# Optimization experiments

Measured on AMD Instinct MI355X. Metric: run time of the kernel, lower is better.

Reference implementation:

```python
"""Two layers of a hybrid causal decoder trunk with parallel gated token mixers.

Each layer:
  h  = x + RMSNorm_post( W_out( sum_b sigmoid(g_b(xn)) * P_b(mixer_b(xn)) ) ),  xn = RMSNorm_pre(x)
       mixers (all fed from ONE combined input projection of xn):
         A: MoBA block-sparse attention (blocks of 256, top-3 past blocks + own causal block, rotary)
         B: GLA chunked linear attention with low-rank data-dependent gated state
         C: Conformer convolution module (GLU -> causal depthwise conv(31) -> LayerNorm -> swish)
  x' = h + RMSNorm_post( W_down( relu(W_up RMSNorm_pre(h))^2 ) )
Inputs: x (BATCH, SEQ, D_MODEL) float32, positions (BATCH, SEQ) int32, per-layer weights stacked on a
leading DEPTH axis. Output: (BATCH, SEQ, D_MODEL).
"""
import jax, jax.numpy as jnp
from jax import lax

D_MODEL = 1024
BATCH = 8
SEQ = 2048
DEPTH = 2

MOBA_HEADS = 8
MOBA_HEAD_DIM = D_MODEL // 16
MOBA_WIDTH = MOBA_HEADS * MOBA_HEAD_DIM
MOBA_BLOCK = 256
MOBA_TOPK = 3
MOBA_Q_CHUNK = 64
ROPE_THETA = 10000.0
GLA_HEADS = 4
GLA_DK = D_MODEL // 16
GLA_DV = D_MODEL // 8
GLA_KW = GLA_HEADS * GLA_DK
GLA_VW = GLA_HEADS * GLA_DV
GLA_RANK = 16
GLA_TEMP = 16.0
GLA_CHUNK = 64
CONV_CH = D_MODEL // 2
CONV_WIDTH = 31
D_FF = 4 * D_MODEL
N_BRANCH = 3
EPS = 1e-6
NEG = -1e30
IN_SIZES = (MOBA_WIDTH, MOBA_WIDTH, MOBA_WIDTH,
            GLA_KW, GLA_KW, GLA_VW, GLA_RANK, GLA_VW,
            CONV_CH, CONV_CH,
            N_BRANCH * D_MODEL)
IN_WIDTH = sum(IN_SIZES)


def rms_norm(x, g):
    xf = x.astype(jnp.float32)
    y = xf * lax.rsqrt(jnp.mean(xf * xf, axis=-1, keepdims=True) + EPS)
    return (y * g.astype(jnp.float32)).astype(x.dtype)


def layer_norm(x, g, b):
    xf = x.astype(jnp.float32)
    mu = jnp.mean(xf, axis=-1, keepdims=True)
    var = jnp.mean(jnp.square(xf - mu), axis=-1, keepdims=True)
    y = (xf - mu) * lax.rsqrt(var + EPS)
    return (y * g.astype(jnp.float32) + b.astype(jnp.float32)).astype(x.dtype)


def rope_tables(positions):
    half = MOBA_HEAD_DIM // 2
    inv_freq = ROPE_THETA ** (-jnp.arange(half, dtype=jnp.float32) / half)
    ang = positions.astype(jnp.float32)[..., None] * inv_freq
    return jnp.cos(ang)[:, :, None, :], jnp.sin(ang)[:, :, None, :]


def apply_rope(x, cos, sin):
    xf = x.astype(jnp.float32)
    x1, x2 = jnp.split(xf, 2, axis=-1)
    return jnp.concatenate([x1 * cos - x2 * sin, x2 * cos + x1 * sin], axis=-1).astype(x.dtype)


def gather_blocks(blocks, idx):
    return jax.vmap(jax.vmap(lambda t, i: t[i]))(blocks, idx)


def moba_attention(q, k, v):
    B, H, S, Dh = q.shape
    nb = -(-S // MOBA_BLOCK)
    pad = nb * MOBA_BLOCK - S
    kb = jnp.pad(k, ((0, 0), (0, 0), (0, pad), (0, 0))).reshape(B, H, nb, MOBA_BLOCK, Dh)
    vb = jnp.pad(v, ((0, 0), (0, 0), (0, pad), (0, 0))).reshape(B, H, nb, MOBA_BLOCK, Dh)
    kmean = jnp.mean(kb.astype(jnp.float32), axis=3)
    gate = jnp.einsum('bhsd,bhnd->bhsn', q.astype(jnp.float32), kmean)
    qblk = jnp.arange(S) // MOBA_BLOCK
    past = jnp.arange(nb)[None, :] < qblk[:, None]
    gate = jnp.where(past, gate, -jnp.inf)
    n_sel = min(MOBA_TOPK, nb)
    _, gidx = lax.top_k(gate, n_sel)
    sel_valid = jnp.arange(n_sel)[None, :] < qblk[:, None]
    scale = Dh ** -0.5
    n_qc = S // MOBA_Q_CHUNK

    def chunk(c):
        start = c * MOBA_Q_CHUNK
        qc = lax.dynamic_slice_in_dim(q, start, MOBA_Q_CHUNK, axis=2)
        idx = lax.dynamic_slice_in_dim(gidx, start, MOBA_Q_CHUNK, axis=2)
        valid = lax.dynamic_slice_in_dim(sel_valid, start, MOBA_Q_CHUNK, axis=0)
        own = start // MOBA_BLOCK
        k_own = lax.dynamic_index_in_dim(kb, own, axis=2, keepdims=False)
        v_own = lax.dynamic_index_in_dim(vb, own, axis=2, keepdims=False)
        qpos = start + jnp.arange(MOBA_Q_CHUNK)
        kpos = own * MOBA_BLOCK + jnp.arange(MOBA_BLOCK)
        s_own = jnp.einsum('bhqd,bhkd->bhqk', qc, k_own).astype(jnp.float32) * scale
        s_own = jnp.where(kpos[None, :] <= qpos[:, None], s_own, NEG)
        scores = [s_own]
        for i in range(n_sel):
            k_g = gather_blocks(kb, idx[..., i])
            s = jnp.einsum('bhqd,bhqkd->bhqk', qc, k_g).astype(jnp.float32) * scale
            scores.append(jnp.where(valid[:, i][:, None], s, NEG))
        p = jax.nn.softmax(jnp.concatenate(scores, axis=-1), axis=-1).astype(v.dtype)
        out = jnp.einsum('bhqk,bhkd->bhqd', p[..., :MOBA_BLOCK], v_own)
        for i in range(n_sel):
            v_g = gather_blocks(vb, idx[..., i])
            p_i = p[..., MOBA_BLOCK * (i + 1):MOBA_BLOCK * (i + 2)]
            out = out + jnp.einsum('bhqk,bhqkd->bhqd', p_i, v_g)
        return out

    out = lax.map(chunk, jnp.arange(n_qc))
    return out.transpose(1, 2, 0, 3, 4).reshape(B, H, S, Dh)


def gla_attention(q, k, v, g):
    B, H, S, dk = q.shape
    dv = v.shape[-1]
    nc = S // GLA_CHUNK

    def to_chunks(t):
        return t.astype(jnp.float32).reshape(B, H, nc, GLA_CHUNK, t.shape[-1]).transpose(2, 0, 1, 3, 4)

    qc, kc, vc, gc = to_chunks(q * (dk ** -0.5)), to_chunks(k), to_chunks(v), to_chunks(g)
    causal = jnp.tril(jnp.ones((GLA_CHUNK, GLA_CHUNK), dtype=bool))[:, :, None]

    def step(state, inp):
        qi, ki, vi, gi = inp
        G = jnp.cumsum(gi, axis=2)
        diff = G[:, :, :, None, :] - G[:, :, None, :, :]
        decay = jnp.exp(jnp.where(causal, diff, -jnp.inf))
        A = jnp.einsum('bhid,bhjd,bhijd->bhij', qi, ki, decay)
        o = jnp.einsum('bhij,bhjv->bhiv', A, vi) + jnp.einsum('bhid,bhdv->bhiv', qi * jnp.exp(G), state)
        G_last = G[:, :, -1:, :]
        k_dec = ki * jnp.exp(G_last - G)
        state = state * jnp.exp(G_last[:, :, 0, :])[..., None] + jnp.einsum('bhjd,bhjv->bhdv', k_dec, vi)
        return state, o

    state0 = jnp.zeros((B, H, dk, dv), jnp.float32)
    _, o = lax.scan(step, state0, (qc, kc, vc, gc))
    return o.transpose(1, 2, 0, 3, 4).reshape(B, H, S, dv)


def conformer_conv(a, gate, w_dw, b_dw, g_ln, b_ln):
    u = a * jax.nn.sigmoid(gate)
    y = lax.conv_general_dilated(u, w_dw[:, None, :].astype(u.dtype), window_strides=(1,),
                                 padding=((CONV_WIDTH - 1, 0),),
                                 dimension_numbers=('NWC', 'WIO', 'NWC'),
                                 feature_group_count=CONV_CH) + b_dw
    return jax.nn.silu(layer_norm(y, g_ln, b_ln))


def hybrid_mixer(xn, cos, sin, w_in, b_gate, w_gla_a2, b_gla_a, g_gla_norm, w_dw, b_dw,
                 g_conv_ln, b_conv_ln, w_moba_o, w_gla_o, w_conv_o, w_mix_out):
    B, S, _ = xn.shape
    z = xn @ w_in
    points, acc = [], 0
    for s in IN_SIZES[:-1]:
        acc += s
        points.append(acc)
    mq, mk, mv, lq, lk, lv, la, lr, ca, cg, gates = jnp.split(z, points, axis=-1)

    def moba_heads(t, rot):
        t = t.reshape(B, S, MOBA_HEADS, MOBA_HEAD_DIM)
        t = apply_rope(t, cos, sin) if rot else t
        return t.transpose(0, 2, 1, 3)
    ya = moba_attention(moba_heads(mq, True), moba_heads(mk, True), moba_heads(mv, False))
    ya = ya.transpose(0, 2, 1, 3).reshape(B, S, MOBA_WIDTH) @ w_moba_o

    logdecay = jax.nn.log_sigmoid((la @ w_gla_a2 + b_gla_a).astype(jnp.float32)) / GLA_TEMP
    def gla_heads(t, d):
        return t.reshape(B, S, GLA_HEADS, d).transpose(0, 2, 1, 3)
    ob = gla_attention(gla_heads(lq, GLA_DK), gla_heads(lk, GLA_DK), gla_heads(lv, GLA_DV),
                       gla_heads(logdecay, GLA_DK))
    ob = ob.transpose(0, 2, 1, 3).astype(xn.dtype)
    ob = rms_norm(ob, g_gla_norm) * jax.nn.silu(lr.reshape(B, S, GLA_HEADS, GLA_DV))
    yb = ob.reshape(B, S, GLA_VW) @ w_gla_o

    yc = conformer_conv(ca, cg, w_dw, b_dw, g_conv_ln, b_conv_ln) @ w_conv_o

    g_a, g_b, g_c = jnp.split(jax.nn.sigmoid(gates + b_gate), N_BRANCH, axis=-1)
    return (g_a * ya + g_b * yb + g_c * yc) @ w_mix_out


def sq_relu_mlp(xn, w_up, w_down):
    return jnp.square(jax.nn.relu(xn @ w_up)) @ w_down


def setup_inputs(seed: int = 0) -> dict:
    key = jax.random.key(seed)
    ks = jax.random.split(key, 24)
    f32 = jnp.float32

    def nrm(k, shape, fan_in):
        return jax.random.normal(k, shape, f32) * (fan_in ** -0.5)

    def gain(k, shape):
        return 1.0 + 0.02 * jax.random.normal(k, shape, f32)

    def bias(k, shape, s):
        return s * jax.random.normal(k, shape, f32)

    L = DEPTH
    return {
        'x': jax.random.normal(ks[0], (BATCH, SEQ, D_MODEL), f32),
        'positions': jnp.broadcast_to(jnp.arange(SEQ, dtype=jnp.int32), (BATCH, SEQ)),
        'g_mix_pre': gain(ks[1], (L, D_MODEL)),
        'w_in': nrm(ks[2], (L, D_MODEL, IN_WIDTH), D_MODEL),
        'b_gate': bias(ks[3], (L, N_BRANCH * D_MODEL), 0.1),
        'w_gla_a2': nrm(ks[4], (L, GLA_RANK, GLA_KW), GLA_RANK),
        'b_gla_a': bias(ks[5], (L, GLA_KW), 0.1),
        'g_gla_norm': gain(ks[6], (L, GLA_DV)),
        'w_dw': nrm(ks[7], (L, CONV_WIDTH, CONV_CH), CONV_WIDTH),
        'b_dw': bias(ks[8], (L, CONV_CH), 0.02),
        'g_conv_ln': gain(ks[9], (L, CONV_CH)),
        'b_conv_ln': bias(ks[10], (L, CONV_CH), 0.02),
        'w_moba_o': nrm(ks[11], (L, MOBA_WIDTH, D_MODEL), MOBA_WIDTH),
        'w_gla_o': nrm(ks[12], (L, GLA_VW, D_MODEL), GLA_VW),
        'w_conv_o': nrm(ks[13], (L, CONV_CH, D_MODEL), CONV_CH),
        'w_mix_out': nrm(ks[14], (L, D_MODEL, D_MODEL), D_MODEL),
        'g_mix_post': gain(ks[15], (L, D_MODEL)),
        'g_mlp_pre': gain(ks[16], (L, D_MODEL)),
        'w_mlp_up': nrm(ks[17], (L, D_MODEL, D_FF), D_MODEL),
        'w_mlp_down': nrm(ks[18], (L, D_FF, D_MODEL), D_FF),
        'g_mlp_post': gain(ks[19], (L, D_MODEL)),
    }


def reference(x, positions, g_mix_pre, w_in, b_gate, w_gla_a2, b_gla_a, g_gla_norm, w_dw, b_dw,
              g_conv_ln, b_conv_ln, w_moba_o, w_gla_o, w_conv_o, w_mix_out, g_mix_post,
              g_mlp_pre, w_mlp_up, w_mlp_down, g_mlp_post):
    cos, sin = rope_tables(positions)
    h = x
    for l in range(DEPTH):
        y = hybrid_mixer(rms_norm(h, g_mix_pre[l]), cos, sin, w_in[l], b_gate[l], w_gla_a2[l],
                         b_gla_a[l], g_gla_norm[l], w_dw[l], b_dw[l], g_conv_ln[l], b_conv_ln[l],
                         w_moba_o[l], w_gla_o[l], w_conv_o[l], w_mix_out[l])
        h = h + rms_norm(y, g_mix_post[l])
        y = sq_relu_mlp(rms_norm(h, g_mlp_pre[l]), w_mlp_up[l], w_mlp_down[l])
        h = h + rms_norm(y, g_mlp_post[l])
    return h
```

## Files before the change

### kernel.hip

```cpp
#include <hip/hip_runtime.h>
#include <hip/hip_cooperative_groups.h>
#include <cstdio>
#include <cstdint>
namespace cg = cooperative_groups;
namespace pg8 {
#define PG8_LAS __attribute__((address_space(3)))
typedef unsigned short bf16_t;
typedef short bf16x8 __attribute__((ext_vector_type(8)));
typedef float f32x4 __attribute__((ext_vector_type(4)));
typedef unsigned u32x4 __attribute__((ext_vector_type(4)));
constexpr int BM = 256, BK = 64, HALF = 128, HTB = HALF * BK * 2  , STAGE_BYTES = 8 * HTB, NXCD = 8, WGM = 8;

__host__ __device__ __forceinline__ int lds_byte(int r, int c) { const int st = (r >> 4) * 2 + (c >> 5), rr = r & 15, cc = c & 31, ob = rr * 64 + cc * 2; return st * 1024 + (ob ^ (((ob >> 9) & 1) << 5)); }
__host__ __device__ __forceinline__ void stage_rc(int b, int& R, int& C) { const int st = b / 1024, sb = b % 1024, swz = sb ^ (((sb >> 9) & 1) << 5); R = (st >> 1) * 16 + swz / 64; C = (st & 1) * 32 + (swz % 64) / 2; }
__host__ __device__ __forceinline__ int perm32(int rho) { const int n = rho >> 4, i = rho & 15; return 8 * (i >> 2) + 4 * n + (i & 3); }

struct Unit { int pm, pn; };
struct Gemm { const bf16_t* A; const bf16_t* Bt; int M, N, K; };

struct StaticOrder {
    int nM, nN, nwg, G, c;
    __host__ __device__ void init(int M, int N, int G_, int c_) { nM = M / BM; nN = N / BM; nwg = nM * nN; G = G_; c = c_; }
    __host__ __device__ bool next(int i, Unit& u) const {
        const long L = (long)i * G + c; if (L >= nwg) return false;
// ... 525 lines not shown
#define XB_XGEN(j)  (2304 + 64 * (j))
#define XB_TOP      3328
#define XB_TOPGEN   3392
#define XCD_BAR_WORDS 3456
#define XB_SPIN_CAP (1u << 18)

__device__ __forceinline__ unsigned xb_ld(unsigned* p)              { return __hip_atomic_load(p, __ATOMIC_RELAXED, __HIP_MEMORY_SCOPE_AGENT); }
__device__ __forceinline__ unsigned xb_add(unsigned* p, unsigned v) { return __hip_atomic_fetch_add(p, v, __ATOMIC_RELAXED, __HIP_MEMORY_SCOPE_AGENT); }
__device__ __forceinline__ unsigned xb_xcc_id() { return (unsigned)__builtin_amdgcn_s_getreg((3 << 11) | 20) & 0xFu; }
#define XB_SPIN(cond, bar) do { unsigned _sp = 0; while (cond) { __builtin_amdgcn_s_sleep(1); \
    if ((++_sp & 255u) == 0u) { if (xb_ld(&(bar)[XB_TMO])) break; if (_sp > XB_SPIN_CAP) { atomicAdd(&(bar)[XB_TMO], 1u); break; } } } } while (0)

struct XcdBarrier {
    unsigned* bar; unsigned x;
    volatile LAS unsigned* st;
};

__device__ __forceinline__ XcdBarrier xcd_barrier_post(unsigned* bar, volatile LAS unsigned* st) {
    XcdBarrier b; b.bar = bar; b.x = xb_xcc_id(); b.st = st;
    if (threadIdx.x == 0) (void)xb_add(&bar[XB_XCNT(b.x)], 1u);
    return b;
}
__device__ __forceinline__ void xcd_barrier_complete(unsigned* bar, unsigned x, unsigned& nloc, unsigned& nx) {
    const unsigned G = gridDim.x * gridDim.y * gridDim.z;
    unsigned sum, cnt, mine, sp = 0u;
    for (;;) {
        sum = 0u; cnt = 0u; mine = 0u;
#pragma unroll
        for (unsigned j = 0; j < 16; ++j) { const unsigned c = xb_ld(&bar[XB_XCNT(j)]); sum += c; cnt += (c > 0u) ? 1u : 0u; mine = (j == x) ? c : mine; }
        if (sum == G) break;
        __builtin_amdgcn_s_sleep(1);
        if ((++sp & 255u) == 0u) { if (xb_ld(&bar[XB_TMO])) break; if (sp > XB_SPIN_CAP) { atomicAdd(&bar[XB_TMO], 1u); break; } }
    }
    nloc = mine > 0u ? mine : 1u; nx = cnt > 0u ? cnt : 1u;
}

__device__ __forceinline__ void xcd_barrier(const XcdBarrier& b) {
    asm volatile("s_waitcnt vmcnt(0)" ::: "memory");
    __syncthreads();
    if (threadIdx.x == 0) {
        unsigned* bar = b.bar;
        __builtin_amdgcn_s_waitcnt(0);
        unsigned nloc = b.st[0], nx = b.st[1];
        if (nloc == 0u) { xcd_barrier_complete(bar, b.x, nloc, nx); b.st[0] = nloc; b.st[1] = nx; }
        const unsigned old = xb_add(&bar[XB_XSUB(b.x)], 1u);
        const unsigned gen = old / nloc;
        if (old + 1u == (gen + 1u) * nloc) {
            __builtin_amdgcn_fence(__ATOMIC_RELEASE, "agent");
            asm volatile("s_waitcnt vmcnt(0)" ::: "memory");
            const unsigned og = xb_add(&bar[XB_TOP], 1u);
            const unsigned tg = og / nx;
            if (og + 1u == (tg + 1u) * nx) xb_add(&bar[XB_TOPGEN], 1u);
            else XB_SPIN(xb_ld(&bar[XB_TOPGEN]) == tg, bar);
            __builtin_amdgcn_fence(__ATOMIC_ACQUIRE, "agent");
            xb_add(&bar[XB_XGEN(b.x)], 1u);
            asm volatile("s_waitcnt vmcnt(0)" ::: "memory");
        } else {
            XB_SPIN(xb_ld(&bar[XB_XGEN(b.x)]) == gen, bar);
            __builtin_amdgcn_fence(__ATOMIC_ACQUIRE, "agent");
            asm volatile("s_waitcnt vmcnt(0)" ::: "memory");
        }
    }
    __syncthreads();
}
typedef unsigned short bf16;
typedef unsigned v4u __attribute__((ext_vector_type(4)));
typedef unsigned v2u __attribute__((ext_vector_type(2)));
typedef float f32x4 __attribute__((ext_vector_type(4)));
typedef float f32x2 __attribute__((ext_vector_type(2)));
typedef float f32x16 __attribute__((ext_vector_type(16)));
typedef short bf16x8 __attribute__((ext_vector_type(8)));
constexpr int NB = 8, SEQ = 2048, DM = 1024, M = NB * SEQ, DFF = 4096;
constexpr int NIN = 7424;
constexpr int NMIX = 4352;
constexpr float EPS = 1e-6f;
constexpr size_t MiB = 1u << 20;
constexpr size_t WS_CTL = 0, WS_ROPEC = 1 * MiB, WS_ROPES = 3 * MiB, WS_KMEAN = 5 * MiB;
constexpr size_t WS_WIN = 6 * MiB, WS_WBO = WS_WIN + (size_t)NIN * DM * 2, WS_WMIX = WS_WBO + 3 * MiB, WS_WUP = WS_WMIX + 2 * MiB, WS_WDN = WS_WUP + 8 * MiB;
static_assert(WS_WDN + 8 * MiB <= 42 * MiB, "weights");
constexpr size_t WS_XN = 42 * MiB;
constexpr size_t WS_Q = 74 * MiB, WS_LR = 90 * MiB, WS_CONV = 106 * MiB, WS_K = 122 * MiB, WS_V = 138 * MiB, WS_LQ = 154 * MiB, WS_LK = 162 * MiB, WS_LV = 170 * MiB,
                 WS_CA = 186 * MiB, WS_CG = 202 * MiB, WS_G = 218 * MiB;
constexpr size_t WS_YB = 122 * MiB, WS_MB = 74 * MiB, WS_Y = 106 * MiB, WS_H = 74 * MiB, WS_Y2 = 202 * MiB, WS_END = 256 * MiB;
constexpr int LDS_RING = 131072, LDS_BYTES = LDS_RING + 1024;

__device__ __forceinline__ unsigned f2bf(float f) { unsigned u = __builtin_bit_cast(unsigned, f); return (u + 0x7fffu + ((u >> 16) & 1u)) >> 16; }
__device__ __forceinline__ unsigned pk2(float lo, float hi) { return pg8::cvt_pk_bf16(lo, hi); }
__device__ __forceinline__ float bflo(unsigned w) { return __uint_as_float(w << 16); }
__device__ __forceinline__ float bfhi(unsigned w) { return __uint_as_float(w & 0xffff0000u); }
__device__ __forceinline__ float bf1(unsigned short h) { return __uint_as_float(((unsigned)h) << 16); }
__device__ __forceinline__ float sigmf(float x) { return 1.0f / (1.0f + __expf(-x)); }
__device__ __forceinline__ float wave_sum(float v) {
#pragma unroll
    for (int o = 1; o < 64; o <<= 1) v += __shfl_xor(v, o);
    return v;
}
__constant__ float c_inv_freq[32] = {1.0f, 0.7498942613601685f, 0.5623413324356079f, 0.4216965138912201f, 0.3162277638912201f, 0.23713737726211548f, 0.17782793939113617f, 0.133352130651474f, 0.10000000149011612f, 0.07498941570520401f, 0.05623413249850273f, 0.04216965287923813f, 0.03162277489900589f, 0.023713737726211548f, 0.017782794311642647f, 0.01333521492779255f, 0.009999999776482582f, 0.007498941849917173f, 0.005623413249850273f, 0.0042169648222625256f, 0.003162277629598975f, 0.00237137358635664f, 0.0017782794311642647f, 0.0013335214462131262f, 0.0010000000474974513f, 0.0007498942431993783f, 0.000562341301701963f, 0.0004216965171508491f, 0.0003162277571391314f, 0.00023713737027719617f, 0.00017782794020604342f, 0.0001333521504420787f};

__device__ __forceinline__ int src_inproj(int n) {
    if (n < 1024) { const int sec = n >> 9, w = n & 511, hd = w >> 6, j = w & 63; return sec * 512 + hd * 64 + (j >> 1) + 32 * (j & 1); }
    if (n < 2560) return n;
    if (n < 2816) return -(n - 2560) - 1;
    return n - 240;
}
template <bool INPROJ> __device__ __forceinline__ void wt_item(const float* W, int K, int ldw, int nblk, bf16* WT, const float* A2, LAS float* scr, int item, int lane) {
    const int kb = item / nblk, nb = item % nblk, k0 = 64 * kb, n0 = 32 * nb;
    const int nd = n0 + (lane & 31); const int src = INPROJ ? src_inproj(nd) : nd;
    if (INPROJ && src < 0) {
        const int nn = -(src + 1);
        float a2[16];
#pragma unroll
        for (int r = 0; r < 16; ++r) a2[r] = A2[r * 256 + nn];
#pragma unroll 2
        for (int i = 0; i < 32; ++i) { const int kk = 2 * i + (lane >> 5); const float* wr = W + (size_t)(k0 + kk) * ldw + 2560; float s = 0.f;
#pragma unroll
            for (int r = 0; r < 16; r += 4) { const f32x4 w4 = *(const f32x4*)(wr + r); s += w4[0] * a2[r] + w4[1] * a2[r + 1] + w4[2] * a2[r + 2] + w4[3] * a2[r + 3]; }
            scr[kk * 33 + (lane & 31)] = s; }
    } else {
#pragma unroll 8
        for (int i = 0; i < 32; ++i) { const int kk = 2 * i + (lane >> 5); scr[kk * 33 + (lane & 31)] = W[(size_t)(k0 + kk) * ldw + src]; }
    }
    asm volatile("s_waitcnt lgkmcnt(0)" ::: "memory");
    const int c = lane & 7;
#pragma unroll
    for (int j = 0; j < 4; ++j) { const int n = (lane >> 3) + 8 * j; const LAS float* s = scr + (8 * c) * 33 + n;
        v4u o; o.x = pk2(s[0 * 33], s[1 * 33]); o.y = pk2(s[2 * 33], s[3 * 33]); o.z = pk2(s[4 * 33], s[5 * 33]); o.w = pk2(s[6 * 33], s[7 * 33]);
        *(v4u*)(WT + (size_t)(n0 + n) * K + k0 + 8 * c) = o; }
    asm volatile("s_waitcnt lgkmcnt(0)" ::: "memory");
}
struct LayerW { const float *w_in, *a2, *w_mo, *w_go, *w_co, *w_mix, *w_up, *w_dn; };
__device__ __forceinline__ void convert_weights(const LayerW& L, unsigned char* ws, LAS unsigned char* lds, int gw, int NGW, int wave, int lane) {
    LAS float* scr = (LAS float*)(lds + wave * 16384);
    bf16* Win = (bf16*)(ws + WS_WIN); bf16* Wbo = (bf16*)(ws + WS_WBO); bf16* Wmix = (bf16*)(ws + WS_WMIX); bf16* Wup = (bf16*)(ws + WS_WUP); bf16* Wdn = (bf16*)(ws + WS_WDN);
    constexpr int I_IN = (DM / 64) * (NIN / 32), I_BO = (512 / 64) * (DM / 32), I_MIX = (DM / 64) * (DM / 32), I_UP = (DM / 64) * (DFF / 32), I_DN = (DFF / 64) * (DM / 32);
    constexpr int NITEMS = I_IN + 3 * I_BO + I_MIX + I_UP + I_DN;
    for (int it = gw; it < NITEMS; it += NGW) {
        int r = it;
        if (r < I_IN) { wt_item<true>(L.w_in, DM, 7184, NIN / 32, Win, L.a2, scr, r, lane); continue; } r -= I_IN;
        if (r < I_BO) { wt_item<false>(L.w_mo, 512, DM, DM / 32, Wbo, nullptr, scr, r, lane); continue; } r -= I_BO;
        if (r < I_BO) { wt_item<false>(L.w_go, 512, DM, DM / 32, Wbo + 512 * 1024, nullptr, scr, r, lane); continue; } r -= I_BO;
        if (r < I_BO) { wt_item<false>(L.w_co, 512, DM, DM / 32, Wbo + 2 * 512 * 1024, nullptr, scr, r, lane); continue; } r -= I_BO;
        if (r < I_MIX) { wt_item<false>(L.w_mix, DM, DM, DM / 32, Wmix, nullptr, scr, r, lane); continue; } r -= I_MIX;
        if (r < I_UP) { wt_item<false>(L.w_up, DM, DFF, DFF / 32, Wup, nullptr, scr, r, lane); continue; } r -= I_UP;
        wt_item<false>(L.w_dn, DFF, DM, DM / 32, Wdn, nullptr, scr, r, lane);
    }
}
__device__ __forceinline__ void row_phase(const float* hin, const bf16* Y, const float* gY, float* hout, const float* gN, bf16* XN, int gw, int NGW, int lane) {
    for (int m = gw; m < M; m += NGW) {
        const f32x4* xr = (const f32x4*)(hin + (size_t)m * DM) + lane;
        f32x4 v[4];
#pragma unroll
        for (int j = 0; j < 4; ++j) v[j] = xr[64 * j];
        if (Y) {
            const v2u* yr = (const v2u*)(Y + (size_t)m * DM) + lane; f32x4 y[4]; float s = 0.f;
#pragma unroll
            for (int j = 0; j < 4; ++j) { const v2u w = yr[64 * j]; y[j] = (f32x4){bflo(w.x), bfhi(w.x), bflo(w.y), bfhi(w.y)}; s += (y[j].x * y[j].x + y[j].y * y[j].y) + (y[j].z * y[j].z + y[j].w * y[j].w); }
            const float rstd = rsqrtf(wave_sum(s) * (1.f / DM) + EPS);
            f32x4* ho = (f32x4*)(hout + (size_t)m * DM) + lane;
#pragma unroll
            for (int j = 0; j < 4; ++j) { const f32x4 g = ((const f32x4*)gY)[lane + 64 * j]; v[j] = v[j] + y[j] * rstd * g; ho[64 * j] = v[j]; }
        }
        if (XN) {
            float s = 0.f;
#pragma unroll
            for (int j = 0; j < 4; ++j) s += (v[j].x * v[j].x + v[j].y * v[j].y) + (v[j].z * v[j].z + v[j].w * v[j].w);
            const float rstd = rsqrtf(wave_sum(s) * (1.f / DM) + EPS);
            v2u* o8 = (v2u*)(XN + (size_t)m * DM) + lane;
#pragma unroll
            for (int j = 0; j < 4; ++j) { const f32x4 g = ((const f32x4*)gN)[lane + 64 * j]; const f32x4 t = v[j] * rstd * g; v2u w; w.x = pk2(t.x, t.y); w.y = pk2(t.z, t.w); o8[64 * j] = w; }
        }
    }
}
constexpr int GL_QS = 0, GL_KS = 9216, GL_KT = 18432, GL_VT = 27648, GL_AS = 46080, GL_ST = 55296, GL_OS = 92160, GL_TOT = 125952, GL_DEC = 128000;
__device__ __forceinline__ int crow16(int r, int hi) { return (r & 3) + 8 * (r >> 2) + 4 * hi; }
__device__ __forceinline__ void gla_unit(int bh, const bf16* lq, const bf16* lk, const bf16* lv, const float* gdec, bf16* lr, const float* gnorm, LAS unsigned char* lds) {
    int tid_l = threadIdx.x; asm volatile("" : "+v"(tid_l));
    const int tid = tid_l, lane = tid & 63, l31 = lane & 31, hi = lane >> 5; const int w = __builtin_amdgcn_readfirstlane(tid >> 6);
    const int b = bh >> 2, hh = bh & 3; const size_t rowbase = (size_t)b * SEQ;
    LAS bf16* Qs = (LAS bf16*)(lds + GL_QS); LAS bf16* Ks = (LAS bf16*)(lds + GL_KS); LAS bf16* KT = (LAS bf16*)(lds + GL_KT); LAS bf16* VT = (LAS bf16*)(lds + GL_VT);
    LAS bf16* As = (LAS bf16*)(lds + GL_AS); LAS bf16* ST = (LAS bf16*)(lds + GL_ST); LAS float* Os = (LAS float*)(lds + GL_OS); LAS float* tot = (LAS float*)(lds + GL_TOT); LAS float* dec = (LAS float*)(lds + GL_DEC);
    const int dt = w >> 2, vt = w & 3;
    f32x16 sacc;
#pragma unroll
    for (int r = 0; r < 16; ++r) sacc[r] = 0.f;
    for (int i = tid; i < 128 * 72 / 2; i += 512) ((LAS unsigned*)ST)[i] = 0u;
    for (int c = 0; c < SEQ / 64; ++c) {
        const size_t r0 = rowbase + (size_t)c * 64 + 8 * w;
        float gl[8]; unsigned short qv[8], kv[8], vv0[8], vv1[8];
#pragma unroll
        for (int t = 0; t < 8; ++t) { const size_t row = r0 + t; gl[t] = gdec[row * 256 + hh * 64 + lane]; qv[t] = lq[row * 256 + hh * 64 + lane]; kv[t] = lk[row * 256 + hh * 64 + lane];
            vv0[t] = lv[row * 512 + hh * 128 + lane]; vv1[t] = lv[row * 512 + hh * 128 + 64 + lane]; }
#pragma unroll
        for (int t = 1; t < 8; ++t) gl[t] += gl[t - 1];
        tot[w * 64 + lane] = gl[7];
        __syncthreads();
        float off = 0.f, glast = 0.f;
#pragma unroll
        for (int j = 0; j < 8; ++j) { const float tj = tot[j * 64 + lane]; glast += tj; if (j < w) off += tj; }
        unsigned kt[4];
#pragma unroll
        for (int t = 0; t < 8; t += 2) {
            const float G0 = off + gl[t], G1 = off + gl[t + 1];
            const float q0 = bf1(qv[t]) * __expf(G0), q1 = bf1(qv[t + 1]) * __expf(G1), k0 = bf1(kv[t]) * __expf(-G0), k1 = bf1(kv[t + 1]) * __expf(-G1);
            const unsigned qp = pk2(q0, q1), kp = pk2(k0, k1);
            Qs[(8 * w + t) * 72 + lane] = (bf16)(qp & 0xffffu); Qs[(8 * w + t + 1) * 72 + lane] = (bf16)(qp >> 16);
            Ks[(8 * w + t) * 72 + lane] = (bf16)(kp & 0xffffu); Ks[(8 * w + t + 1) * 72 + lane] = (bf16)(kp >> 16);
            kt[t >> 1] = kp; }
        *(LAS v4u*)(KT + lane * 72 + 8 * w) = (v4u){kt[0], kt[1], kt[2], kt[3]};
        *(LAS v4u*)(VT + lane * 72 + 8 * w) = (v4u){(unsigned)vv0[0] | ((unsigned)vv0[1] << 16), (unsigned)vv0[2] | ((unsigned)vv0[3] << 16), (unsigned)vv0[4] | ((unsigned)vv0[5] << 16), (unsigned)vv0[6] | ((unsigned)vv0[7] << 16)};
        *(LAS v4u*)(VT + (64 + lane) * 72 + 8 * w) = (v4u){(unsigned)vv1[0] | ((unsigned)vv1[1] << 16), (unsigned)vv1[2] | ((unsigned)vv1[3] << 16), (unsigned)vv1[4] | ((unsigned)vv1[5] << 16), (unsigned)vv1[6] | ((unsigned)vv1[7] << 16)};
        if (w == 0) dec[lane] = __expf(glast);
        __syncthreads();
        {
#pragma unroll
            for (int kk = 0; kk < 4; ++kk) { const bf16x8 a = *(const LAS bf16x8*)(KT + (32 * dt + l31) * 72 + kk * 16 + hi * 8), bb = *(const LAS bf16x8*)(VT + (32 * vt + l31) * 72 + kk * 16 + hi * 8);
                sacc = __builtin_amdgcn_mfma_f32_32x32x16_bf16(a, bb, sacc, 0, 0, 0); }
            LAS bf16* Sn = ST + ((c + 1) & 1) * (128 * 72);
#pragma unroll
            for (int g = 0; g < 4; ++g) { const int d0 = 32 * dt + 8 * g + 4 * hi; const f32x4 dv = *(const LAS f32x4*)(dec + d0);
                sacc[4 * g] *= dv[0]; sacc[4 * g + 1] *= dv[1]; sacc[4 * g + 2] *= dv[2]; sacc[4 * g + 3] *= dv[3];
                *(LAS v2u*)(Sn + (32 * vt + l31) * 72 + d0) = (v2u){pk2(sacc[4 * g], sacc[4 * g + 1]), pk2(sacc[4 * g + 2], sacc[4 * g + 3])}; }
        }
        if (w < 3) {
            const int it = (w == 0) ? 0 : 1, jt = (w == 2) ? 1 : 0;
            f32x16 a16;
#pragma unroll
            for (int r = 0; r < 16; ++r) a16[r] = 0.f;
#pragma unroll
            for (int kk = 0; kk < 4; ++kk) { const bf16x8 a = *(const LAS bf16x8*)(Ks + (32 * jt + l31) * 72 + kk * 16 + hi * 8), bb = *(const LAS bf16x8*)(Qs + (32 * it + l31) * 72 + kk * 16 + hi * 8);
                a16 = __builtin_amdgcn_mfma_f32_32x32x16_bf16(a, bb, a16, 0, 0, 0); }
            const int i = 32 * it + l31;
#pragma unroll
            for (int g = 0; g < 4; ++g) { const int j0 = 32 * jt + 8 * g + 4 * hi;
                const float x0 = (j0 <= i) ? a16[4 * g] : 0.f, x1 = (j0 + 1 <= i) ? a16[4 * g + 1] : 0.f, x2 = (j0 + 2 <= i) ? a16[4 * g + 2] : 0.f, x3 = (j0 + 3 <= i) ? a16[4 * g + 3] : 0.f;
                *(LAS v2u*)(As + i * 72 + j0) = (v2u){pk2(x0, x1), pk2(x2, x3)}; }
        }
        __syncthreads();
        {
            f32x16 o16;
#pragma unroll
            for (int r = 0; r < 16; ++r) o16[r] = 0.f;
            const LAS bf16* Sc = ST + (c & 1) * (128 * 72);
#pragma unroll
            for (int kk = 0; kk < 4; ++kk) { const bf16x8 a = *(const LAS bf16x8*)(Qs + (32 * dt + l31) * 72 + kk * 16 + hi * 8), bb = *(const LAS bf16x8*)(Sc + (32 * vt + l31) * 72 + kk * 16 + hi * 8);
                o16 = __builtin_amdgcn_mfma_f32_32x32x16_bf16(a, bb, o16, 0, 0, 0); }
#pragma unroll
            for (int kk = 0; kk < 4; ++kk) if (kk < 2 || dt == 1) { const bf16x8 a = *(const LAS bf16x8*)(As + (32 * dt + l31) * 72 + kk * 16 + hi * 8), bb = *(const LAS bf16x8*)(VT + (32 * vt + l31) * 72 + kk * 16 + hi * 8);
                o16 = __builtin_amdgcn_mfma_f32_32x32x16_bf16(a, bb, o16, 0, 0, 0); }
#pragma unroll
            for (int r = 0; r < 16; ++r) Os[(32 * dt + crow16(r, hi)) * 132 + 32 * vt + l31] = o16[r];
        }
        __syncthreads();
        {
            const int i = tid >> 3, v0 = (tid & 7) * 16;
            f32x4 o[4]; float ss = 0.f;
#pragma unroll
            for (int j = 0; j < 4; ++j) { o[j] = *(const LAS f32x4*)(Os + i * 132 + v0 + 4 * j); ss += (o[j].x * o[j].x + o[j].y * o[j].y) + (o[j].z * o[j].z + o[j].w * o[j].w); }
            ss += __shfl_xor(ss, 1); ss += __shfl_xor(ss, 2); ss += __shfl_xor(ss, 4);
            const float rstd = rsqrtf(ss * (1.f / 128.f) + EPS);
            bf16* rp = lr + (rowbase + (size_t)c * 64 + i) * 512 + hh * 128 + v0;
            const v4u ra = *(const v4u*)rp, rb = *(const v4u*)(rp + 8);
            const float rr[16] = {bflo(ra.x), bfhi(ra.x), bflo(ra.y), bfhi(ra.y), bflo(ra.z), bfhi(ra.z), bflo(ra.w), bfhi(ra.w), bflo(rb.x), bfhi(rb.x), bflo(rb.y), bfhi(rb.y), bflo(rb.z), bfhi(rb.z), bflo(rb.w), bfhi(rb.w)};
            float out[16];
#pragma unroll
            for (int j = 0; j < 4; ++j) { const f32x4 gn = *(const f32x4*)(gnorm + v0 + 4 * j);
#pragma unroll
                for (int e = 0; e < 4; ++e) { const float r = rr[4 * j + e]; out[4 * j + e] = o[j][e] * rstd * gn[e] * (r * sigmf(r)); } }
            *(v4u*)rp = (v4u){pk2(out[0], out[1]), pk2(out[2], out[3]), pk2(out[4], out[5]), pk2(out[6], out[7])};
            *(v4u*)(rp + 8) = (v4u){pk2(out[8], out[9]), pk2(out[10], out[11]), pk2(out[12], out[13]), pk2(out[14], out[15])};
        }
    }
    __syncthreads();
}
__device__ __forceinline__ void conv_unit(int cu, const bf16* ca, const bf16* cg, bf16* outp, const float* wdw, const float* bdw, const float* gln, const float* bln, LAS unsigned char* lds) {
    int tid_l = threadIdx.x; asm volatile("" : "+v"(tid_l));
    const int tid = tid_l, lane = tid & 63; const int w = __builtin_amdgcn_readfirstlane(tid >> 6);
    const size_t row0 = (size_t)cu * 32; const int s0 = (int)(row0 % SEQ);
    LAS unsigned* us = (LAS unsigned*)lds;
    LAS float* ys = (LAS float*)(lds + 62 * 1024);
    for (int idx = tid; idx < 62 * 64; idx += 512) { const int r = idx >> 6, ch = idx & 63; const int s = s0 - 30 + r;
        v4u o = (v4u){0u, 0u, 0u, 0u};
        if (s >= 0) { const size_t off = (row0 + r - 30) * 512 + ch * 8; const v4u a = *(const v4u*)(ca + off), g = *(const v4u*)(cg + off);
            o.x = pk2(bflo(a.x) * sigmf(bflo(g.x)), bfhi(a.x) * sigmf(bfhi(g.x))); o.y = pk2(bflo(a.y) * sigmf(bflo(g.y)), bfhi(a.y) * sigmf(bfhi(g.y)));
            o.z = pk2(bflo(a.z) * sigmf(bflo(g.z)), bfhi(a.z) * sigmf(bfhi(g.z))); o.w = pk2(bflo(a.w) * sigmf(bflo(g.w)), bfhi(a.w) * sigmf(bfhi(g.w))); }
        *(LAS v4u*)(us + r * 256 + ch * 4) = o; }
    const int cp = tid & 255, th = tid >> 8;
    float w0[31], w1[31];
#pragma unroll
    for (int k = 0; k < 31; ++k) { const f32x2 ww = *(const f32x2*)(wdw + k * 512 + 2 * cp); w0[k] = ww.x; w1[k] = ww.y; }
    const f32x2 bb = *(const f32x2*)(bdw + 2 * cp);
    __syncthreads();
#pragma unroll 1
    for (int tq = 0; tq < 4; ++tq) {
        const int t0 = th * 16 + tq * 4;
        unsigned uw[34];
#pragma unroll
        for (int r = 0; r < 34; ++r) uw[r] = us[(t0 + r) * 256 + cp];
#pragma unroll
        for (int tt = 0; tt < 4; ++tt) { float y0 = bb.x, y1 = bb.y;
#pragma unroll
            for (int k = 0; k < 31; ++k) { y0 += w0[k] * bflo(uw[tt + k]); y1 += w1[k] * bfhi(uw[tt + k]); }
            *(LAS f32x2*)(ys + (t0 + tt) * 512 + 2 * cp) = (f32x2){y0, y1}; }
    }
    __syncthreads();
#pragma unroll 1
    for (int tt = 0; tt < 4; ++tt) { const int t = 4 * w + tt;
        const f32x4 a = *(const LAS f32x4*)(ys + t * 512 + lane * 8), b = *(const LAS f32x4*)(ys + t * 512 + lane * 8 + 4);
        const float mean = wave_sum((a.x + a.y) + (a.z + a.w) + (b.x + b.y) + (b.z + b.w)) * (1.f / 512.f);
        const f32x4 da = a - mean, db = b - mean;
        const float var = wave_sum((da.x * da.x + da.y * da.y) + (da.z * da.z + da.w * da.w) + (db.x * db.x + db.y * db.y) + (db.z * db.z + db.w * db.w)) * (1.f / 512.f);
        const float rstd = rsqrtf(var + EPS);
        const f32x4 g0 = *(const f32x4*)(gln + lane * 8), g1 = *(const f32x4*)(gln + lane * 8 + 4), b0 = *(const f32x4*)(bln + lane * 8), b1 = *(const f32x4*)(bln + lane * 8 + 4);
        f32x4 y0 = da * rstd * g0 + b0, y1 = db * rstd * g1 + b1;
#pragma unroll
        for (int e = 0; e < 4; ++e) { y0[e] = y0[e] * sigmf(y0[e]); y1[e] = y1[e] * sigmf(y1[e]); }
        *(v4u*)(outp + (row0 + t) * 512 + lane * 8) = (v4u){pk2(y0.x, y0.y), pk2(y0.z, y0.w), pk2(y1.x, y1.y), pk2(y1.z, y1.w)}; }
    __syncthreads();
}

struct Params { const float* in[21]; float* out; unsigned char* ws; };
template <int l> __device__ __forceinline__ void layer_body(const Params& p, LAS unsigned char* lds, unsigned char* lds_raw, const XcdBarrier& xbar) {
    int tid_l = threadIdx.x; asm volatile("" : "+v"(tid_l));
    const int tid = tid_l, lane = tid & 63, wave = __builtin_amdgcn_readfirstlane(tid >> 6);
    const int G = gridDim.x, bx = blockIdx.x;
    const int vcu = (G % 8 == 0) ? (bx % 8) * (G / 8) + bx / 8 : bx;
    const int gw = vcu * 8 + wave, NGW = G * 8;
    unsigned char* ws = p.ws;
    unsigned* ctl = (unsigned*)(ws + WS_CTL);
    float* ropec = (float*)(ws + WS_ROPEC); float* ropes = (float*)(ws + WS_ROPES); float* kmean = (float*)(ws + WS_KMEAN);
    bf16* XN = (bf16*)(ws + WS_XN);
    const float* x = p.in[0];
    float* hbuf = p.out;
    {
        const float* hin = (l == 0) ? x : hbuf;
        {
            pg8::Gemm g{(const pg8::bf16_t*)XN, (const pg8::bf16_t*)(ws + WS_WIN), M, NMIX, DM}; pg8::StaticOrder S; S.init(M, NMIX + 0, G, bx);
            pg8::EpiInproj E{(bf16*)(ws + WS_Q), (bf16*)(ws + WS_K), (bf16*)(ws + WS_V), (bf16*)(ws + WS_LQ), (bf16*)(ws + WS_LK), (bf16*)(ws + WS_LV), (bf16*)(ws + WS_LR), (bf16*)(ws + WS_CA), (bf16*)(ws + WS_CG),
                             (float*)(ws + WS_G), kmean, ropec, ropes, p.in[6] + l * 256, 0.125f * 1.4426950408889634f};
#ifndef NO_G1
            pg8::gemm_phase<pg8::EpiInproj, pg8::StaticOrder, true, true>(lds, g, S, E);
#endif
        }
        xcd_barrier(xbar);
        {
            LAS unsigned* slot = (LAS unsigned*)(lds + LDS_RING);
            for (;;) {
                __syncthreads();
                if (tid == 0) *slot = atomicAdd(ctl + 64 * l, 1u);
                __syncthreads();
                const int u = (int)*slot;
                if (u >= 32 + 512 + 512) break;
#ifndef NO_GLA
                if (u < 32) gla_unit(u, (const bf16*)(ws + WS_LQ), (const bf16*)(ws + WS_LK), (const bf16*)(ws + WS_LV), (const float*)(ws + WS_G), (bf16*)(ws + WS_LR), p.in[7] + l * 128, lds);
#endif
#ifndef NO_ATTN
                if (u >= 32 && u < 544) { const int a = u - 32, qb = 7 - (a >> 6), bh = a & 63;
                    attn_body::attn_unit<8>(bh >> 3, bh & 7, qb, (const attn_body::bf16*)(ws + WS_Q), (const attn_body::bf16*)(ws + WS_K), (const attn_body::bf16*)(ws + WS_V), (attn_body::bf16*)(ws + WS_Q), kmean, (char*)lds_raw); }
#endif
#ifndef NO_CONV
                if (u >= 544) conv_unit(u - 544, (const bf16*)(ws + WS_CA), (const bf16*)(ws + WS_CG), (bf16*)(ws + WS_CONV), p.in[8] + l * 31 * 512, p.in[9] + l * 512, p.in[10] + l * 512, p.in[11] + l * 512, lds);
#endif
            }
        }
        xcd_barrier(xbar);
        {
            pg8::Gemm g{(const pg8::bf16_t*)(ws + WS_Q), (const pg8::bf16_t*)(ws + WS_WBO), 3 * M, 3 * DM, 512}; pg8::SchedBranch S{G, bx};
            pg8::EpiStore<0> E{(bf16*)(ws + WS_YB), DM, 4, (size_t)M * DM};
#ifndef NO_G2
            pg8::gemm_phase<pg8::EpiStore<0>, pg8::SchedBranch, true, true>(lds, g, S, E);
#endif
        }
        xcd_barrier(xbar);
        {
            pg8::Gemm g{(const pg8::bf16_t*)XN, (const pg8::bf16_t*)(ws + WS_WIN) + (size_t)NMIX * DM, M, 3 * DM, DM}; pg8::SchedGates S{G, bx};
            pg8::EpiGate E{(const bf16*)(ws + WS_YB), (size_t)M * DM, (bf16*)(ws + WS_MB), p.in[4] + l * 3072};
#ifndef NO_G3
            pg8::gemm_phase<pg8::EpiGate, pg8::SchedGates, true, true>(lds, g, S, E);
#endif
        }
        xcd_barrier(xbar);
        {
            pg8::Gemm g{(const pg8::bf16_t*)(ws + WS_MB), (const pg8::bf16_t*)(ws + WS_WMIX), M, DM, DM}; pg8::StaticOrder S; S.init(M, DM, G, bx);
            pg8::EpiStore<0> E{(bf16*)(ws + WS_Y), DM, 1 << 20, 0};
#ifndef NO_G4
            pg8::gemm_phase<pg8::EpiStore<0>, pg8::StaticOrder, true, true>(lds, g, S, E);
#endif
        }
        xcd_barrier(xbar);
        row_phase(hin, (const bf16*)(ws + WS_Y), p.in[16] + l * DM, hbuf, p.in[17] + l * DM, XN, gw, NGW, lane);
        xcd_barrier(xbar);
        {
            pg8::Gemm g{(const pg8::bf16_t*)XN, (const pg8::bf16_t*)(ws + WS_WUP), M, DFF, DM}; pg8::StaticOrder S; S.init(M, DFF, G, bx);
            pg8::EpiStore<1> E{(bf16*)(ws + WS_H), DFF, 1 << 20, 0};
#ifndef NO_G5
            pg8::gemm_phase<pg8::EpiStore<1>, pg8::StaticOrder, true, true>(lds, g, S, E);
#endif
        }
        xcd_barrier(xbar);
        {
            pg8::Gemm g{(const pg8::bf16_t*)(ws + WS_H), (const pg8::bf16_t*)(ws + WS_WDN), M, DM, DFF}; pg8::StaticOrder S; S.init(M, DM, G, bx);
            pg8::EpiStore<0> E{(bf16*)(ws + WS_Y2), DM, 1 << 20, 0};
#ifndef NO_G6
            pg8::gemm_phase<pg8::EpiStore<0>, pg8::StaticOrder, true, true>(lds, g, S, E);
#endif
        }
        xcd_barrier(xbar);
        if (l == 0) {
            LayerW L{p.in[3] + (size_t)DM * 7184, p.in[5] + 16 * 256, p.in[12] + 512 * DM, p.in[13] + 512 * DM, p.in[14] + 512 * DM, p.in[15] + DM * DM, p.in[18] + (size_t)DM * DFF, p.in[19] + (size_t)DFF * DM};
    #ifndef NO_CVT
        convert_weights(L, ws, lds, gw, NGW, wave, lane);
#endif
            for (int i = bx * 512 + tid; i < 64 * 512; i += G * 512) kmean[i] = 0.f;
            row_phase(hbuf, (const bf16*)(ws + WS_Y2), p.in[20], hbuf, p.in[2] + DM, XN, gw, NGW, lane);
            xcd_barrier(xbar);
        } else {
            row_phase(hbuf, (const bf16*)(ws + WS_Y2), p.in[20] + DM, hbuf, nullptr, nullptr, gw, NGW, lane);
        }
        }
}
__global__ void __launch_bounds__(512, 2) mk_fwd(Params p) {
    extern __shared__ __attribute__((aligned(16))) unsigned char lds_raw[];
    cg::grid_group grid = cg::this_grid();
    LAS unsigned char* lds = (LAS unsigned char*)lds_raw;
    if (threadIdx.x < 64) ((LAS unsigned*)(lds + LDS_RING + 256))[threadIdx.x] = 0u;
    __syncthreads();
    const XcdBarrier xbar = xcd_barrier_post((unsigned*)(p.ws + WS_CTL) + 4096, (volatile LAS unsigned*)(lds + LDS_RING + 256));
    const int tid = threadIdx.x, lane = tid & 63, wave = __builtin_amdgcn_readfirstlane(tid >> 6);
    const int G = gridDim.x, bx = blockIdx.x;
    const int vcu = (G % 8 == 0) ? (bx % 8) * (G / 8) + bx / 8 : bx;
    const int gw = vcu * 8 + wave, NGW = G * 8;
    unsigned char* ws = p.ws;
    unsigned* ctl = (unsigned*)(ws + WS_CTL);
    float* ropec = (float*)(ws + WS_ROPEC); float* ropes = (float*)(ws + WS_ROPES); float* kmean = (float*)(ws + WS_KMEAN);
    bf16* XN = (bf16*)(ws + WS_XN);
    const float* x = p.in[0]; const int* positions = (const int*)p.in[1];
    float* hbuf = p.out;

    {
        LayerW L{p.in[3], p.in[5], p.in[12], p.in[13], p.in[14], p.in[15], p.in[18], p.in[19]};
#ifndef NO_CVT
        convert_weights(L, ws, lds, gw, NGW, wave, lane);
#endif
        for (int i = bx * 512 + tid; i < M * 32; i += G * 512) { const int m = i >> 5, f = i & 31; const float ang = (float)positions[m] * c_inv_freq[f];
            const double rev = (double)ang * 0.15915494309189535; const float fr = (float)(rev - __builtin_rint(rev));
            ropec[i] = __builtin_amdgcn_cosf(fr); ropes[i] = __builtin_amdgcn_sinf(fr); }
        for (int i = bx * 512 + tid; i < 64 * 512; i += G * 512) kmean[i] = 0.f;
// ... 31 lines not shown
```

Baseline: 1.965 ms.

## Split GLA recurrence into parallel chunk-group state pass and output pass

Replaces the 32 sequential GLA units, each walking the full 2048-token sequence, with a two-pass scheme. Pass 1 runs 224 units, each computing the local state and total decay of one 256-token group, and writes them to workspace. After an extra grid barrier, pass 3 runs 256 units that rebuild the incoming state from the earlier groups' partials and produce outputs for their own group. The aim is to remove the long serial GLA critical path in the mixer phase and expose more parallelism. It also adds register prefetch of the next chunk's loads. The cost is an extra barrier, redundant state combination, and extra workspace traffic.

```diff
diff --git a/kernel.hip b/kernel.hip
--- a/kernel.hip
+++ b/kernel.hip
@@ -631,6 +631,7 @@
 constexpr size_t WS_Q = 74 * MiB, WS_LR = 90 * MiB, WS_CONV = 106 * MiB, WS_K = 122 * MiB, WS_V = 138 * MiB, WS_LQ = 154 * MiB, WS_LK = 162 * MiB, WS_LV = 170 * MiB,
                  WS_CA = 186 * MiB, WS_CG = 202 * MiB, WS_G = 218 * MiB;
 constexpr size_t WS_YB = 122 * MiB, WS_MB = 74 * MiB, WS_Y = 106 * MiB, WS_H = 74 * MiB, WS_Y2 = 202 * MiB, WS_END = 256 * MiB;
+constexpr size_t WS_SLOC = 234 * MiB, WS_DTOT = 242 * MiB;
 constexpr int LDS_RING = 131072, LDS_BYTES = LDS_RING + 1024;
 
 __device__ __forceinline__ unsigned f2bf(float f) { unsigned u = __builtin_bit_cast(unsigned, f); return (u + 0x7fffu + ((u >> 16) & 1u)) >> 16; }
@@ -722,38 +723,56 @@
 }
 constexpr int GL_QS = 0, GL_KS = 9216, GL_KT = 18432, GL_VT = 27648, GL_AS = 46080, GL_ST = 55296, GL_OS = 92160, GL_TOT = 125952, GL_DEC = 128000;
 __device__ __forceinline__ int crow16(int r, int hi) { return (r & 3) + 8 * (r >> 2) + 4 * hi; }
-__device__ __forceinline__ void gla_unit(int bh, const bf16* lq, const bf16* lk, const bf16* lv, const float* gdec, bf16* lr, const float* gnorm, LAS unsigned char* lds) {
+template <int PASS> __device__ __forceinline__ void gla_unit(int bh, int grp, const bf16* lq, const bf16* lk, const bf16* lv, const float* gdec, bf16* lr, const float* gnorm, float* Sloc, float* Dtot, LAS unsigned char* lds) {
     int tid_l = threadIdx.x; asm volatile("" : "+v"(tid_l));
     const int tid = tid_l, lane = tid & 63, l31 = lane & 31, hi = lane >> 5; const int w = __builtin_amdgcn_readfirstlane(tid >> 6);
-    const int b = bh >> 2, hh = bh & 3; const size_t rowbase = (size_t)b * SEQ;
+    const int b = bh >> 2, hh = bh & 3; const size_t rowbase = (size_t)b * SEQ + (size_t)grp * 256;
     LAS bf16* Qs = (LAS bf16*)(lds + GL_QS); LAS bf16* Ks = (LAS bf16*)(lds + GL_KS); LAS bf16* KT = (LAS bf16*)(lds + GL_KT); LAS bf16* VT = (LAS bf16*)(lds + GL_VT);
     LAS bf16* As = (LAS bf16*)(lds + GL_AS); LAS bf16* ST = (LAS bf16*)(lds + GL_ST); LAS float* Os = (LAS float*)(lds + GL_OS); LAS float* tot = (LAS float*)(lds + GL_TOT); LAS float* dec = (LAS float*)(lds + GL_DEC);
     const int dt = w >> 2, vt = w & 3;
     f32x16 sacc;
 #pragma unroll
     for (int r = 0; r < 16; ++r) sacc[r] = 0.f;
-    for (int i = tid; i < 128 * 72 / 2; i += 512) ((LAS unsigned*)ST)[i] = 0u;
-    for (int c = 0; c < SEQ / 64; ++c) {
-        const size_t r0 = rowbase + (size_t)c * 64 + 8 * w;
+    float gl_n[8]; unsigned short qv_n[8], kv_n[8], vv0_n[8], vv1_n[8];
+#define GLA_LOAD(ci) do { const size_t r0_ = rowbase + (size_t)(ci) * 64 + 8 * w; _Pragma("unroll") for (int t = 0; t < 8; ++t) { const size_t row = r0_ + t; gl_n[t] = gdec[row * 256 + hh * 64 + lane]; \
+        if (PASS == 3) qv_n[t] = lq[row * 256 + hh * 64 + lane]; kv_n[t] = lk[row * 256 + hh * 64 + lane]; vv0_n[t] = lv[row * 512 + hh * 128 + lane]; vv1_n[t] = lv[row * 512 + hh * 128 + 64 + lane]; } } while (0)
+    GLA_LOAD(0);
+    if (PASS == 3) {
+        for (int g2 = 0; g2 < grp; ++g2) { const float* sl = Sloc + ((size_t)(bh * 8 + g2) * 8 + w) * 1024 + lane; const float* dp = Dtot + (size_t)(bh * 8 + g2) * 64 + 32 * dt + 4 * hi;
+#pragma unroll
+            for (int g = 0; g < 4; ++g) { const f32x4 dv = *(const f32x4*)(dp + 8 * g);
+#pragma unroll
+                for (int e2 = 0; e2 < 4; ++e2) sacc[4 * g + e2] = sacc[4 * g + e2] * dv[e2] + sl[(4 * g + e2) * 64]; } }
+#pragma unroll
+        for (int g = 0; g < 4; ++g) { const int d0 = 32 * dt + 8 * g + 4 * hi;
+            *(LAS v2u*)(ST + (32 * vt + l31) * 72 + d0) = (v2u){pk2(sacc[4 * g], sacc[4 * g + 1]), pk2(sacc[4 * g + 2], sacc[4 * g + 3])}; }
+    }
+    float gsum = 0.f;
+#pragma unroll 1
+    for (int c = 0; c < 4; ++c) {
         float gl[8]; unsigned short qv[8], kv[8], vv0[8], vv1[8];
 #pragma unroll
-        for (int t = 0; t < 8; ++t) { const size_t row = r0 + t; gl[t] = gdec[row * 256 + hh * 64 + lane]; qv[t] = lq[row * 256 + hh * 64 + lane]; kv[t] = lk[row * 256 + hh * 64 + lane];
-            vv0[t] = lv[row * 512 + hh * 128 + lane]; vv1[t] = lv[row * 512 + hh * 128 + 64 + lane]; }
+        for (int t = 0; t < 8; ++t) { gl[t] = gl_n[t]; qv[t] = qv_n[t]; kv[t] = kv_n[t]; vv0[t] = vv0_n[t]; vv1[t] = vv1_n[t]; }
+        v4u ra, rb; bf16* rp = lr + (rowbase + (size_t)c * 64 + (tid >> 3)) * 512 + hh * 128 + (tid & 7) * 16;
+        if (PASS == 3) { ra = *(const v4u*)rp; rb = *(const v4u*)(rp + 8); }
 #pragma unroll
         for (int t = 1; t < 8; ++t) gl[t] += gl[t - 1];
         tot[w * 64 + lane] = gl[7];
         __syncthreads();
+        if (c < 3) GLA_LOAD(c + 1);
         float off = 0.f, glast = 0.f;
 #pragma unroll
         for (int j = 0; j < 8; ++j) { const float tj = tot[j * 64 + lane]; glast += tj; if (j < w) off += tj; }
+        gsum += glast;
         unsigned kt[4];
 #pragma unroll
         for (int t = 0; t < 8; t += 2) {
             const float G0 = off + gl[t], G1 = off + gl[t + 1];
-            const float q0 = bf1(qv[t]) * __expf(G0), q1 = bf1(qv[t + 1]) * __expf(G1), k0 = bf1(kv[t]) * __expf(-G0), k1 = bf1(kv[t + 1]) * __expf(-G1);
-            const unsigned qp = pk2(q0, q1), kp = pk2(k0, k1);
-            Qs[(8 * w + t) * 72 + lane] = (bf16)(qp & 0xffffu); Qs[(8 * w + t + 1) * 72 + lane] = (bf16)(qp >> 16);
-            Ks[(8 * w + t) * 72 + lane] = (bf16)(kp & 0xffffu); Ks[(8 * w + t + 1) * 72 + lane] = (bf16)(kp >> 16);
+            const float k0 = bf1(kv[t]) * __expf(-G0), k1 = bf1(kv[t + 1]) * __expf(-G1);
+            const unsigned kp = pk2(k0, k1);
+            if (PASS == 3) { const float q0 = bf1(qv[t]) * __expf(G0), q1 = bf1(qv[t + 1]) * __expf(G1); const unsigned qp = pk2(q0, q1);
+                Qs[(8 * w + t) * 72 + lane] = (bf16)(qp & 0xffffu); Qs[(8 * w + t + 1) * 72 + lane] = (bf16)(qp >> 16);
+                Ks[(8 * w + t) * 72 + lane] = (bf16)(kp & 0xffffu); Ks[(8 * w + t + 1) * 72 + lane] = (bf16)(kp >> 16); }
             kt[t >> 1] = kp; }
         *(LAS v4u*)(KT + lane * 72 + 8 * w) = (v4u){kt[0], kt[1], kt[2], kt[3]};
         *(LAS v4u*)(VT + lane * 72 + 8 * w) = (v4u){(unsigned)vv0[0] | ((unsigned)vv0[1] << 16), (unsigned)vv0[2] | ((unsigned)vv0[3] << 16), (unsigned)vv0[4] | ((unsigned)vv0[5] << 16), (unsigned)vv0[6] | ((unsigned)vv0[7] << 16)};
@@ -768,8 +787,9 @@
 #pragma unroll
             for (int g = 0; g < 4; ++g) { const int d0 = 32 * dt + 8 * g + 4 * hi; const f32x4 dv = *(const LAS f32x4*)(dec + d0);
                 sacc[4 * g] *= dv[0]; sacc[4 * g + 1] *= dv[1]; sacc[4 * g + 2] *= dv[2]; sacc[4 * g + 3] *= dv[3];
-                *(LAS v2u*)(Sn + (32 * vt + l31) * 72 + d0) = (v2u){pk2(sacc[4 * g], sacc[4 * g + 1]), pk2(sacc[4 * g + 2], sacc[4 * g + 3])}; }
-        }
+                if (PASS == 3) *(LAS v2u*)(Sn + (32 * vt + l31) * 72 + d0) = (v2u){pk2(sacc[4 * g], sacc[4 * g + 1]), pk2(sacc[4 * g + 2], sacc[4 * g + 3])}; }
+        }
+        if (PASS == 3) {
         if (w < 3) {
             const int it = (w == 0) ? 0 : 1, jt = (w == 2) ? 1 : 0;
             f32x16 a16;
@@ -807,17 +827,23 @@
             for (int j = 0; j < 4; ++j) { o[j] = *(const LAS f32x4*)(Os + i * 132 + v0 + 4 * j); ss += (o[j].x * o[j].x + o[j].y * o[j].y) + (o[j].z * o[j].z + o[j].w * o[j].w); }
             ss += __shfl_xor(ss, 1); ss += __shfl_xor(ss, 2); ss += __shfl_xor(ss, 4);
             const float rstd = rsqrtf(ss * (1.f / 128.f) + EPS);
-            bf16* rp = lr + (rowbase + (size_t)c * 64 + i) * 512 + hh * 128 + v0;
-            const v4u ra = *(const v4u*)rp, rb = *(const v4u*)(rp + 8);
             const float rr[16] = {bflo(ra.x), bfhi(ra.x), bflo(ra.y), bfhi(ra.y), bflo(ra.z), bfhi(ra.z), bflo(ra.w), bfhi(ra.w), bflo(rb.x), bfhi(rb.x), bflo(rb.y), bfhi(rb.y), bflo(rb.z), bfhi(rb.z), bflo(rb.w), bfhi(rb.w)};
             float out[16];
 #pragma unroll
             for (int j = 0; j < 4; ++j) { const f32x4 gn = *(const f32x4*)(gnorm + v0 + 4 * j);
 #pragma unroll
-                for (int e = 0; e < 4; ++e) { const float r = rr[4 * j + e]; out[4 * j + e] = o[j][e] * rstd * gn[e] * (r * sigmf(r)); } }
+                for (int e2 = 0; e2 < 4; ++e2) { const float r = rr[4 * j + e2]; out[4 * j + e2] = o[j][e2] * rstd * gn[e2] * (r * sigmf(r)); } }
             *(v4u*)rp = (v4u){pk2(out[0], out[1]), pk2(out[2], out[3]), pk2(out[4], out[5]), pk2(out[6], out[7])};
             *(v4u*)(rp + 8) = (v4u){pk2(out[8], out[9]), pk2(out[10], out[11]), pk2(out[12], out[13]), pk2(out[14], out[15])};
         }
+        }
+    }
+#undef GLA_LOAD
+    if (PASS == 1) {
+        float* sl = Sloc + ((size_t)(bh * 8 + grp) * 8 + w) * 1024 + lane;
+#pragma unroll
+        for (int r = 0; r < 16; ++r) sl[r * 64] = sacc[r];
+        if (w == 0) Dtot[(size_t)(bh * 8 + grp) * 64 + lane] = __expf(gsum);
     }
     __syncthreads();
 }
@@ -898,19 +924,23 @@
                 if (tid == 0) *slot = atomicAdd(ctl + 64 * l, 1u);
                 __syncthreads();
                 const int u = (int)*slot;
-                if (u >= 32 + 512 + 512) break;
+                if (u >= 512 + 224 + 512) break;
 #ifndef NO_GLA
-                if (u < 32) gla_unit(u, (const bf16*)(ws + WS_LQ), (const bf16*)(ws + WS_LK), (const bf16*)(ws + WS_LV), (const float*)(ws + WS_G), (bf16*)(ws + WS_LR), p.in[7] + l * 128, lds);
+                if (u >= 512 && u < 736) { const int a = u - 512; gla_unit<1>(a / 7, a % 7, (const bf16*)(ws + WS_LQ), (const bf16*)(ws + WS_LK), (const bf16*)(ws + WS_LV), (const float*)(ws + WS_G), (bf16*)(ws + WS_LR), p.in[7] + l * 128, (float*)(ws + WS_SLOC), (float*)(ws + WS_DTOT), lds); }
 #endif
 #ifndef NO_ATTN
-                if (u >= 32 && u < 544) { const int a = u - 32, qb = 7 - (a >> 6), bh = a & 63;
+                if (u < 512) { const int a = u, qb = 7 - (a >> 6), bh = a & 63;
                     attn_body::attn_unit<8>(bh >> 3, bh & 7, qb, (const attn_body::bf16*)(ws + WS_Q), (const attn_body::bf16*)(ws + WS_K), (const attn_body::bf16*)(ws + WS_V), (attn_body::bf16*)(ws + WS_Q), kmean, (char*)lds_raw); }
 #endif
 #ifndef NO_CONV
-                if (u >= 544) conv_unit(u - 544, (const bf16*)(ws + WS_CA), (const bf16*)(ws + WS_CG), (bf16*)(ws + WS_CONV), p.in[8] + l * 31 * 512, p.in[9] + l * 512, p.in[10] + l * 512, p.in[11] + l * 512, lds);
+                if (u >= 736) conv_unit(u - 736, (const bf16*)(ws + WS_CA), (const bf16*)(ws + WS_CG), (bf16*)(ws + WS_CONV), p.in[8] + l * 31 * 512, p.in[9] + l * 512, p.in[10] + l * 512, p.in[11] + l * 512, lds);
 #endif
             }
         }
+        xcd_barrier(xbar);
+#ifndef NO_GLA
+        for (int u = bx; u < 256; u += G) gla_unit<3>(u >> 3, u & 7, (const bf16*)(ws + WS_LQ), (const bf16*)(ws + WS_LK), (const bf16*)(ws + WS_LV), (const float*)(ws + WS_G), (bf16*)(ws + WS_LR), p.in[7] + l * 128, (float*)(ws + WS_SLOC), (float*)(ws + WS_DTOT), lds);
+#endif
         xcd_barrier(xbar);
         {
             pg8::Gemm g{(const pg8::bf16_t*)(ws + WS_Q), (const pg8::bf16_t*)(ws + WS_WBO), 3 * M, 3 * DM, 512}; pg8::SchedBranch S{G, bx};
```

Result: faster. 1.789 ms (-8.9%).
